# Performance work log

Measured on AMD Instinct MI355X. Metric: run time of the kernel, lower is better.

The kernel has to match this reference:

```python
import numpy as np
import jax, jax.numpy as jnp
from jax import lax

D_MODEL = 1024
BATCH = 4
SEQ = 8192
DEPTH = 2

SSD_HEADS = 8
SSD_HEAD_DIM = 64
SSD_INNER = SSD_HEADS * SSD_HEAD_DIM
SSD_GROUPS = 2
SSD_STATE = 128
SSD_CONV = 4
SSD_CHUNK = 128
SSD_XBC = SSD_INNER + 2 * SSD_GROUPS * SSD_STATE
RET_HEADS = 4
RET_QK_DIM = 64
RET_V_DIM = 128
RET_CHUNK = 128
MLA_HEADS = 8
MLA_Q_LORA = 256
MLA_KV_LORA = 128
MLA_NOPE = 64
MLA_ROPE = 32
MLA_V = 64
ATTN_BLOCK = 128
GLA_HEADS = 4
GLA_K_DIM = 64
GLA_V_DIM = 128
GLA_GATE_RANK = 16
GLA_GATE_NORM = 16.0
GLA_CHUNK = 64
N_BRANCHES = 4
BRANCH_WIDTH = 512
D_FF = 4 * D_MODEL
ROPE_THETA = 10000.0
RMS_EPS = 1e-6
MAX_POS_OFFSET = 4096
IN_WIDTH = (SSD_INNER + SSD_XBC + SSD_HEADS
            + RET_HEADS * (2 * RET_QK_DIM + 2 * RET_V_DIM)
            + MLA_Q_LORA + MLA_KV_LORA + MLA_ROPE
            + GLA_HEADS * (2 * GLA_K_DIM + 2 * GLA_V_DIM) + GLA_GATE_RANK
            + N_BRANCHES * D_MODEL)


def rms_norm(x, g, eps=RMS_EPS):
    xf = x.astype(jnp.float32)
    y = xf * lax.rsqrt(jnp.mean(xf * xf, axis=-1, keepdims=True) + eps)
    return (y * g.astype(jnp.float32)).astype(x.dtype)


def rope(x, positions):
    half = x.shape[-1] // 2
    inv_freq = ROPE_THETA ** (-jnp.arange(half, dtype=jnp.float32) / half)
    ang = positions.astype(jnp.float32)[:, :, None, None] * inv_freq
    cos, sin = jnp.cos(ang), jnp.sin(ang)
    xf = x.astype(jnp.float32)
    x1, x2 = xf[..., :half], xf[..., half:]
    return jnp.concatenate([x1 * cos - x2 * sin, x2 * cos + x1 * sin], axis=-1).astype(x.dtype)


def causal_depthwise_conv(x, w, b):
    k = w.shape[0]
    y = lax.conv_general_dilated(x, w[:, None, :], window_strides=(1,), padding=[(k - 1, 0)],
                                 dimension_numbers=('NWC', 'WIO', 'NWC'),
                                 feature_group_count=x.shape[-1])
    return y + b


def scalar_decay_chunked(q, k, v, log_g, chunk):
    b, l, h, n = q.shape
    p = v.shape[-1]
    nc = l // chunk
    qc = q.reshape(b, nc, chunk, h, n)
    kc = k.reshape(b, nc, chunk, h, n)
    vc = v.reshape(b, nc, chunk, h, p)
    a = log_g.astype(jnp.float32).reshape(b, nc, chunk, h).transpose(0, 3, 1, 2)
    cum = jnp.cumsum(a, axis=-1)
    seg = cum[..., :, None] - cum[..., None, :]
    mask = jnp.tril(jnp.ones((chunk, chunk), dtype=bool))
    decay = jnp.exp(jnp.where(mask, seg, -jnp.inf))
    scores = jnp.einsum('bcihn,bcjhn->bhcij', qc, kc) * decay
    y_diag = jnp.einsum('bhcij,bcjhp->bcihp', scores, vc)
    decay_to_end = jnp.exp(cum[..., -1:] - cum)
    states = jnp.einsum('bcjhn,bhcj,bcjhp->bchpn', kc, decay_to_end, vc)
    chunk_decay = jnp.exp(cum[..., -1])

    def step(carry, inp):
        dec, st = inp
        return dec[:, :, None, None] * carry + st, carry

    init = jnp.zeros((b, h, p, n), states.dtype)
    _, prev = lax.scan(step, init, (jnp.moveaxis(chunk_decay, 2, 0), jnp.moveaxis(states, 1, 0)))
    prev = jnp.moveaxis(prev, 0, 1)
    y_off = jnp.einsum('bcihn,bchpn,bhci->bcihp', qc, prev, jnp.exp(cum))
    return (y_diag + y_off).reshape(b, l, h, p).astype(v.dtype)


def gla_chunked(q, k, v, log_g, chunk):
    b, l, h, dk = q.shape
    dv = v.shape[-1]
    nc = l // chunk
    qc = q.reshape(b, nc, chunk, h, dk)
    kc = k.reshape(b, nc, chunk, h, dk)
    vc = v.reshape(b, nc, chunk, h, dv)
    cum = jnp.cumsum(log_g.astype(jnp.float32).reshape(b, nc, chunk, h, dk), axis=2)
    total = cum[:, :, -1:]
    q_in = qc * jnp.exp(cum)
    k_in = kc * jnp.exp(-cum)
    mask = jnp.tril(jnp.ones((chunk, chunk), dtype=bool))
    scores = jnp.where(mask, jnp.einsum('bcihd,bcjhd->bchij', q_in, k_in), 0.0)
    o_intra = jnp.einsum('bchij,bcjhv->bcihv', scores, vc)
    k_st = kc * jnp.exp(total - cum)
    states = jnp.einsum('bcjhd,bcjhv->bchdv', k_st, vc)
    chunk_decay = jnp.exp(total[:, :, 0])

    def step(carry, inp):
        dec, st = inp
        return dec[..., None] * carry + st, carry

    init = jnp.zeros((b, h, dk, dv), states.dtype)
    _, prev = lax.scan(step, init, (jnp.moveaxis(chunk_decay, 1, 0), jnp.moveaxis(states, 1, 0)))
    prev = jnp.moveaxis(prev, 0, 1)
    o_inter = jnp.einsum('bcihd,bchdv->bcihv', q_in, prev)
    return (o_intra + o_inter).reshape(b, l, h, dv).astype(v.dtype)


def causal_attention_blocked(q, k, v, scale):
    b, l, h, d = q.shape
    dv = v.shape[-1]
    nb = l // ATTN_BLOCK
    qb = q.reshape(b, nb, ATTN_BLOCK, h, d).transpose(1, 0, 2, 3, 4)
    starts = jnp.arange(nb, dtype=jnp.int32) * ATTN_BLOCK
    kpos = jnp.arange(l, dtype=jnp.int32)

    def one_block(args):
        qi, s0 = args
        s = jnp.einsum('bqhd,bkhd->bhqk', qi, k, preferred_element_type=jnp.float32) * scale
        qpos = s0 + jnp.arange(ATTN_BLOCK, dtype=jnp.int32)
        s = jnp.where(kpos[None, :] <= qpos[:, None], s, -jnp.inf)
        pr = jax.nn.softmax(s, axis=-1).astype(v.dtype)
        return jnp.einsum('bhqk,bkhd->bqhd', pr, v)

    o = lax.map(one_block, (qb, starts))
    return o.transpose(1, 0, 2, 3, 4).reshape(b, l, h, dv)


def ssd_mixer(z, xbc, dt_raw, conv_w, conv_b, dt_bias, a_log, d_skip, norm_g):
    b, l, _ = z.shape
    xbc = jax.nn.silu(causal_depthwise_conv(xbc, conv_w, conv_b))
    xs, bm, cm = jnp.split(xbc, [SSD_INNER, SSD_INNER + SSD_GROUPS * SSD_STATE], axis=-1)
    xs = xs.reshape(b, l, SSD_HEADS, SSD_HEAD_DIM)
    rep = SSD_HEADS // SSD_GROUPS
    bm = jnp.repeat(bm.reshape(b, l, SSD_GROUPS, SSD_STATE), rep, axis=2)
    cm = jnp.repeat(cm.reshape(b, l, SSD_GROUPS, SSD_STATE), rep, axis=2)
    dt = jax.nn.softplus(dt_raw.astype(jnp.float32) + dt_bias.astype(jnp.float32))
    a = -jnp.exp(a_log.astype(jnp.float32))
    y = scalar_decay_chunked(cm, bm, xs * dt[..., None].astype(xs.dtype), dt * a, SSD_CHUNK)
    y = y + d_skip[:, None] * xs
    y = y.reshape(b, l, SSD_INNER) * jax.nn.silu(z)
    y = rms_norm(y.reshape(b, l, SSD_GROUPS, SSD_INNER // SSD_GROUPS),
                 norm_g.reshape(SSD_GROUPS, SSD_INNER // SSD_GROUPS))
    return y.reshape(b, l, SSD_INNER)


def retention_mixer(q, k, v, g, positions, norm_g):
    b, l, _ = q.shape
    q = rope(q.reshape(b, l, RET_HEADS, RET_QK_DIM), positions)
    k = rope(k.reshape(b, l, RET_HEADS, RET_QK_DIM), positions) * (RET_QK_DIM ** -0.5)
    v = v.reshape(b, l, RET_HEADS, RET_V_DIM)
    log_gamma = jnp.log1p(-jnp.exp2(-5.0 - jnp.arange(RET_HEADS, dtype=jnp.float32)))
    log_g = jnp.broadcast_to(log_gamma, (b, l, RET_HEADS))
    y = scalar_decay_chunked(q, k, v, log_g, RET_CHUNK)
    y = rms_norm(y, norm_g.reshape(RET_HEADS, RET_V_DIM)).reshape(b, l, RET_HEADS * RET_V_DIM)
    return y * jax.nn.silu(g)


def mla_mixer(c_q, c_kv, k_rope, positions, q_norm, w_uq, kv_norm, w_ukv):
    b, l, _ = c_q.shape
    q = (rms_norm(c_q, q_norm) @ w_uq).reshape(b, l, MLA_HEADS, MLA_NOPE + MLA_ROPE)
    q_nope, q_pe = q[..., :MLA_NOPE], rope(q[..., MLA_NOPE:], positions)
    kv = (rms_norm(c_kv, kv_norm) @ w_ukv).reshape(b, l, MLA_HEADS, MLA_NOPE + MLA_V)
    k_nope, v = kv[..., :MLA_NOPE], kv[..., MLA_NOPE:]
    k_pe = rope(k_rope[:, :, None, :], positions)
    q = jnp.concatenate([q_nope, q_pe], axis=-1)
    k = jnp.concatenate([k_nope, jnp.broadcast_to(k_pe, (b, l, MLA_HEADS, MLA_ROPE))], axis=-1)
    o = causal_attention_blocked(q, k, v, (MLA_NOPE + MLA_ROPE) ** -0.5)
    return o.reshape(b, l, MLA_HEADS * MLA_V)


def gla_mixer(q, k, v, gk_low, g, w_gk2, b_gk, norm_g):
    b, l, _ = q.shape
    q = q.reshape(b, l, GLA_HEADS, GLA_K_DIM) * (GLA_K_DIM ** -0.5)
    k = k.reshape(b, l, GLA_HEADS, GLA_K_DIM)
    v = v.reshape(b, l, GLA_HEADS, GLA_V_DIM)
    log_g = jax.nn.log_sigmoid((gk_low @ w_gk2 + b_gk).astype(jnp.float32)) / GLA_GATE_NORM
    o = gla_chunked(q, k, v, log_g.reshape(b, l, GLA_HEADS, GLA_K_DIM), GLA_CHUNK)
    o = rms_norm(o, norm_g.reshape(GLA_HEADS, GLA_V_DIM)).reshape(b, l, GLA_HEADS * GLA_V_DIM)
    return o * jax.nn.silu(g)


def hybrid_layer(x, positions, w_in, b_gate, ssd_conv_w, ssd_conv_b, ssd_dt_bias, ssd_a_log, ssd_d,
                 ssd_norm, ret_norm, mla_q_norm, mla_w_uq, mla_kv_norm, mla_w_ukv, gla_w_gk2, gla_b_gk,
                 gla_norm, w_branch, w_out, norm_pre_mix, norm_post_mix, norm_pre_mlp, norm_post_mlp,
                 w_mlp_in, w_mlp_out):
    b, l, _ = x.shape
    h = rms_norm(x, norm_pre_mix)
    sizes = (SSD_INNER, SSD_XBC, SSD_HEADS,
             RET_HEADS * RET_QK_DIM, RET_HEADS * RET_QK_DIM, RET_HEADS * RET_V_DIM, RET_HEADS * RET_V_DIM,
             MLA_Q_LORA, MLA_KV_LORA, MLA_ROPE,
             GLA_HEADS * GLA_K_DIM, GLA_HEADS * GLA_K_DIM, GLA_HEADS * GLA_V_DIM, GLA_GATE_RANK,
             GLA_HEADS * GLA_V_DIM, N_BRANCHES * D_MODEL)
    idx = [int(s) for s in np.cumsum(sizes)[:-1]]
    (z, xbc, dt_raw, rq, rk, rv, rg, cq, ckv, kr,
     gq, gk, gv, ggk, gg, gate_logits) = jnp.split(h @ w_in, idx, axis=-1)

    y_ssd = ssd_mixer(z, xbc, dt_raw, ssd_conv_w, ssd_conv_b, ssd_dt_bias, ssd_a_log, ssd_d, ssd_norm)
    y_ret = retention_mixer(rq, rk, rv, rg, positions, ret_norm)
    y_mla = mla_mixer(cq, ckv, kr, positions, mla_q_norm, mla_w_uq, mla_kv_norm, mla_w_ukv)
    y_gla = gla_mixer(gq, gk, gv, ggk, gg, gla_w_gk2, gla_b_gk, gla_norm)

    ys = jnp.stack([y_ssd, y_ret, y_mla, y_gla], axis=2)
    branches = jnp.einsum('blnw,nwd->blnd', ys, w_branch)
    gates = jax.nn.sigmoid((gate_logits + b_gate).astype(jnp.float32)).astype(x.dtype)
    merged = jnp.sum(gates.reshape(b, l, N_BRANCHES, D_MODEL) * branches, axis=2)
    x = x + rms_norm(merged @ w_out, norm_post_mix)

    u = jnp.square(jax.nn.relu(rms_norm(x, norm_pre_mlp) @ w_mlp_in))
    return x + rms_norm(u @ w_mlp_out, norm_post_mlp)


def setup_inputs(seed: int = 0) -> dict:
    key = jax.random.key(seed)
    ks = jax.random.split(key, 32)
    f32 = jnp.float32
# ... rest of the reference not shown
```

## Files before the change

### kernel.hip

```cpp
#include <hip/hip_runtime.h>
#include <hip/hip_cooperative_groups.h>
#include <cstdio>
#include <cstdint>
namespace cg = cooperative_groups;
#define DI __device__ __forceinline__
__device__ __forceinline__ int otid() { int t = (int)threadIdx.x; asm volatile("" : "+v"(t)); return t; }
__device__ __forceinline__ int obid() { int b = (int)blockIdx.x; asm volatile("" : "+s"(b)); return b; }
__device__ __forceinline__ unsigned char* ows(unsigned char* w) { asm volatile("" : "+s"(w)); return w; }
namespace pg8 {
#define PG8_LAS __attribute__((address_space(3)))
typedef unsigned short bf16_t;
typedef short bf16x8 __attribute__((ext_vector_type(8)));
typedef float f32x4 __attribute__((ext_vector_type(4)));
typedef unsigned u32x4 __attribute__((ext_vector_type(4)));
constexpr int BM = 256, BK = 64, HALF = 128, HTB = HALF * BK * 2  , STAGE_BYTES = 8 * HTB, NXCD = 8, WGM = 8;

__host__ __device__ __forceinline__ int lds_byte(int r, int c) { const int st = (r >> 4) * 2 + (c >> 5), rr = r & 15, cc = c & 31, ob = rr * 64 + cc * 2; return st * 1024 + (ob ^ (((ob >> 9) & 1) << 5)); }
__host__ __device__ __forceinline__ void stage_rc(int b, int& R, int& C) { const int st = b / 1024, sb = b % 1024, swz = sb ^ (((sb >> 9) & 1) << 5); R = (st >> 1) * 16 + swz / 64; C = (st & 1) * 32 + (swz % 64) / 2; }
__host__ __device__ __forceinline__ int perm32(int rho) { const int n = rho >> 4, i = rho & 15; return 8 * (i >> 2) + 4 * n + (i & 3); }

struct Unit { int pm, pn; };
struct Gemm { const bf16_t* A; const bf16_t* Bt; int M, N, K, lda, ldb; };

struct StaticOrder {
// ... 339 lines not shown
    }
}
DI void phase_norm_res(const KP& p, int hf, const float* xin_base, const float* g1, const float* g2) {
    const int lane = otid() & 63, gw = obid() * 8 + (otid() >> 6), NGW = gridDim.x * 8;
    const float* xin = xin_base + (size_t)hf * TH * DM; float* xo = p.out + (size_t)hf * TH * DM;
    const bf16_t* tb = (const bf16_t*)(ows(p.ws) + WS_T); bf16_t* hn = (bf16_t*)(ows(p.ws) + WS_HN);
    for (int r = gw; r < TH; r += NGW) {
        const u32x2* tr = (const u32x2*)(tb + (size_t)r * DM) + lane; f32x4 tv[4]; float s = 0.f;
#pragma unroll
        for (int j = 0; j < 4; ++j) { const u32x2 w = tr[64 * j]; tv[j][0] = bflo(w.x); tv[j][1] = bfhi(w.x); tv[j][2] = bflo(w.y); tv[j][3] = bfhi(w.y);
            s += (tv[j][0] * tv[j][0] + tv[j][1] * tv[j][1]) + (tv[j][2] * tv[j][2] + tv[j][3] * tv[j][3]); }
        const float rs = rsqrtf(wave_sum(s) * (1.f / DM) + EPS);
        const f32x4* xr = (const f32x4*)(xin + (size_t)r * DM) + lane; f32x4* orow = (f32x4*)(xo + (size_t)r * DM) + lane; float s2 = 0.f;
#pragma unroll
        for (int j = 0; j < 4; ++j) { const f32x4 gg = ((const f32x4*)g1)[lane + 64 * j]; const f32x4 xv = xr[64 * j];
            tv[j] = xv + tv[j] * rs * gg; orow[64 * j] = tv[j];
            s2 += (tv[j][0] * tv[j][0] + tv[j][1] * tv[j][1]) + (tv[j][2] * tv[j][2] + tv[j][3] * tv[j][3]); }
        if (g2) {
            const float rs2 = rsqrtf(wave_sum(s2) * (1.f / DM) + EPS);
            u32x2* o = (u32x2*)(hn + (size_t)r * DM) + lane;
#pragma unroll
            for (int j = 0; j < 4; ++j) { const f32x4 gg = ((const f32x4*)g2)[lane + 64 * j]; u32x2 w; w.x = pk2(tv[j][0] * rs2 * gg[0], tv[j][1] * rs2 * gg[1]); w.y = pk2(tv[j][2] * rs2 * gg[2], tv[j][3] * rs2 * gg[3]); o[64 * j] = w; }
        }
    }
}

DI float ret_loggamma(int h) { return log1pf(-exp2f(-5.0f - (float)h)); }
DI void phase_prep(const KP& p, int ly, int hf) {
    const int tid = otid(), lane = tid & 63, wv = tid >> 6;
    const int gt = obid() * 512 + tid, NT = gridDim.x * 512, gw = obid() * 8 + wv, NGW = gridDim.x * 8;
    bf16_t* proj = (bf16_t*)(ows(p.ws) + WS_PROJ); bf16_t* xbcc = (bf16_t*)(ows(p.ws) + WS_XBCC);
    { const float* cw = p.conv_w + (size_t)ly * 4 * 1024; const float* cb = p.conv_b + (size_t)ly * 1024;
      for (int i = gt; i < TH * 128; i += NT) { const int t = i >> 7, c8 = (i & 127) * 8, l = t & (SEQL - 1);
        float a[8];
#pragma unroll
        for (int e = 0; e < 8; ++e) a[e] = cb[c8 + e];
#pragma unroll
        for (int j = 0; j < 4; ++j) { if (l - 3 + j >= 0) { float xv[8]; unpack8(*(const u32x4*)(proj + (size_t)(t - 3 + j) * NP + C_XBC + c8), xv);
#pragma unroll
            for (int e = 0; e < 8; ++e) a[e] += cw[j * 1024 + c8 + e] * xv[e]; } }
#pragma unroll
        for (int e = 0; e < 8; ++e) a[e] = silu_f(a[e]);
        *(u32x4*)(xbcc + (size_t)t * 1024 + c8) = pack8(a); } }
    { float* dtT = (float*)(ows(p.ws) + WS_DTT); float* cumT = (float*)(ows(p.ws) + WS_CUMT);
      for (int it = gw; it < (TH / 64) * 8; it += NGW) { const int ch = it >> 3, h = it & 7, t = ch * 64 + lane;
        const float dt = softplus_f(bf2f(proj[(size_t)t * NP + C_DT + h]) + p.dt_bias[ly * 8 + h]);
        float a = -__expf(p.a_log[ly * 8 + h]) * dt;
#pragma unroll
        for (int o = 1; o < 64; o <<= 1) { const float y = __shfl_up(a, o); if (lane >= o) a += y; }
        dtT[(size_t)h * TH + t] = dt; cumT[(size_t)h * TH + t] = a; } }
    { const f32x2* rr = (const f32x2*)(ows(p.ws) + WS_ROPER) + (size_t)hf * TH * 32;
      for (int i = gt; i < TH * 32; i += NT) { const int t = i >> 5, r = i & 31, which = r >> 4, h = (r >> 2) & 3, g = r & 3;
        bf16_t* base = proj + (size_t)t * NP + (which ? C_RK : C_RQ) + h * 64 + 8 * g; const float sc = which ? 0.125f : 1.0f;
        float x1[8], x2[8], o1[8], o2[8]; unpack8(*(const u32x4*)base, x1); unpack8(*(const u32x4*)(base + 32), x2);
#pragma unroll
        for (int e = 0; e < 8; ++e) { const f32x2 cs = rr[(size_t)t * 32 + 8 * g + e]; o1[e] = (x1[e] * cs.x - x2[e] * cs.y) * sc; o2[e] = (x2[e] * cs.x + x1[e] * cs.y) * sc; }
        *(u32x4*)base = pack8(o1); *(u32x4*)(base + 32) = pack8(o2); } }
    { const f32x2* rm = (const f32x2*)(ows(p.ws) + WS_ROPEM) + (size_t)hf * TH * 16;
      for (int i = gt; i < TH * 2; i += NT) { const int t = i >> 1, g = i & 1; bf16_t* base = proj + (size_t)t * NP + C_KR + 8 * g;
        float x1[8], x2[8], o1[8], o2[8]; unpack8(*(const u32x4*)base, x1); unpack8(*(const u32x4*)(base + 16), x2);
#pragma unroll
        for (int e = 0; e < 8; ++e) { const f32x2 cs = rm[(size_t)t * 16 + 8 * g + e]; o1[e] = x1[e] * cs.x - x2[e] * cs.y; o2[e] = x2[e] * cs.x + x1[e] * cs.y; }
        *(u32x4*)base = pack8(o1); *(u32x4*)(base + 16) = pack8(o2); } }
    { float* rsq = (float*)(ows(p.ws) + WS_RSQ); float* rskv = (float*)(ows(p.ws) + WS_RSKV);
      for (int it = gw; it < TH / 2; it += NGW) { const int row = it * 2 + (lane >> 5); float xv[8]; unpack8(*(const u32x4*)(proj + (size_t)row * NP + C_CQ + 8 * (lane & 31)), xv);
        float s = 0.f;
#pragma unroll
        for (int e = 0; e < 8; ++e) s += xv[e] * xv[e];
        s = half_sum32(s); if ((lane & 31) == 0) rsq[row] = rsqrtf(s * (1.f / 256.f) + EPS); }
      for (int it = gw; it < TH / 4; it += NGW) { const int row = it * 4 + (lane >> 4); float xv[8]; unpack8(*(const u32x4*)(proj + (size_t)row * NP + C_CKV + 8 * (lane & 15)), xv);
        float s = 0.f;
#pragma unroll
        for (int e = 0; e < 8; ++e) s += xv[e] * xv[e];
#pragma unroll
        for (int o = 1; o < 16; o <<= 1) s += __shfl_xor(s, o);
        if ((lane & 15) == 0) rskv[row] = rsqrtf(s * (1.f / 128.f) + EPS); } }
    { float* gtot = (float*)(ows(p.ws) + WS_GTOT); const float* w2 = p.w_gk2 + (size_t)ly * 16 * 256; const float* bb = p.b_gk + ly * 256;
      for (int it = gw; it < (TH / 64) * 4; it += NGW) { const int ch = it >> 2, h = it & 3, c = h * 64 + lane;
        float w[16];
#pragma unroll
        for (int r = 0; r < 16; ++r) w[r] = w2[r * 256 + c];
        const float b0 = bb[c]; float run = 0.f;
        for (int j = 0; j < 64; ++j) { const size_t t = (size_t)ch * 64 + j; bf16_t* row = proj + t * NP;
            float gl[16]; unpack8(*(const u32x4*)(row + C_GGK), gl); unpack8(*(const u32x4*)(row + C_GGK + 8), gl + 8);
            float xg = b0;
#pragma unroll
            for (int r = 0; r < 16; ++r) xg += gl[r] * w[r];
            run += logsigmoid_f(xg) * (1.0f / 16.0f);
            const float e = __expf(run);
            row[C_GQ + c] = f2bf(bf2f(row[C_GQ + c]) * 0.125f * e);
            row[C_GK + c] = f2bf(bf2f(row[C_GK + c]) / e); }
        gtot[(size_t)ch * 256 + c] = run; } }
}

template <int MIX> struct MixC { static constexpr int H = MIX == 0 ? 8 : 4, DK = MIX == 0 ? 128 : 64, DV = MIX == 0 ? 64 : 128; };
constexpr int LS = 72;
template <int MIX> DI bf16_t* st_base(const KP& p) { return (bf16_t*)(ows(p.ws) + (MIX == 0 ? WS_ST0 : MIX == 1 ? WS_ST1 : WS_ST2)); }
template <int MIX> DI const bf16_t* v_src(const KP& p, int h, size_t t) {
    return MIX == 0 ? (const bf16_t*)(ows(p.ws) + WS_XBCC) + t * 1024 + h * 64 : (const bf16_t*)(ows(p.ws) + WS_PROJ) + t * NP + (MIX == 1 ? C_RV : C_GV) + h * 128; }
template <int MIX> DI const bf16_t* k_src(const KP& p, int h, size_t t) {
    return MIX == 0 ? (const bf16_t*)(ows(p.ws) + WS_XBCC) + t * 1024 + 512 + (h >> 2) * 128 : (const bf16_t*)(ows(p.ws) + WS_PROJ) + t * NP + (MIX == 1 ? C_RK : C_GK) + h * 64; }
template <int MIX> DI const bf16_t* q_src(const KP& p, int h, size_t t) {
    return MIX == 0 ? (const bf16_t*)(ows(p.ws) + WS_XBCC) + t * 1024 + 768 + (h >> 2) * 128 : (const bf16_t*)(ows(p.ws) + WS_PROJ) + t * NP + (MIX == 1 ? C_RQ : C_GQ) + h * 64; }
template <int W, class SRC, class SCL> DI void stage_T(LAS bf16_t* img, int tid, SRC src, SCL scl) {
#pragma unroll
    for (int i = 0; i < W / 64; ++i) { const int idx = tid + 512 * i, tok = idx / (W / 8), ch = 8 * (idx % (W / 8));
        float v[8]; unpack8(*(const u32x4*)(src(tok) + ch), v); const float s = scl(tok);
#pragma unroll
        for (int e = 0; e < 8; ++e) img[(ch + e) * LS + tok] = f2bf(v[e] * s); }
}
template <int MIX> DI void pass1_item(const KP& p, int item, LAS unsigned char* lds) {
    constexpr int H = MixC<MIX>::H, DK = MixC<MIX>::DK, DV = MixC<MIX>::DV;
    const int tid = otid(), lane = tid & 63, wv = tid >> 6, l32 = lane & 31, hi = lane >> 5;
    const int c = item & 127, h = (item >> 7) % H, b = item / (128 * H); const size_t t0 = (size_t)b * SEQL + c * 64;
    LAS bf16_t* VtL = (LAS bf16_t*)lds; LAS bf16_t* KtL = VtL + DV * LS;
    const float* dtT = (const float*)(ows(p.ws) + WS_DTT) + (size_t)h * TH; const float* cumT = (const float*)(ows(p.ws) + WS_CUMT) + (size_t)h * TH;
    const float clast = MIX == 0 ? cumT[t0 + 63] : 0.f, lgam = MIX == 1 ? ret_loggamma(h) : 0.f;
    stage_T<DV>(VtL, tid, [&](int tok) { return v_src<MIX>(p, h, t0 + tok); },
                [&](int tok) { return MIX == 0 ? dtT[t0 + tok] * __expf(clast - cumT[t0 + tok]) : MIX == 1 ? __expf((float)(63 - tok) * lgam) : 1.0f; });
    stage_T<DK>(KtL, tid, [&](int tok) { return k_src<MIX>(p, h, t0 + tok); }, [&](int) { return 1.0f; });
    __syncthreads();
    constexpr int NTN = DK / 32; const int mv = wv / NTN, nk = wv % NTN;
    f32x16 acc = zero16();
#pragma unroll
    for (int ks = 0; ks < 4; ++ks) { const bf16x8 a = *(const LAS bf16x8*)(VtL + (32 * mv + l32) * LS + 16 * ks + 8 * hi), bq = *(const LAS bf16x8*)(KtL + (32 * nk + l32) * LS + 16 * ks + 8 * hi);
        acc = MFMA32(a, bq, acc); }
    bf16_t* St = st_base<MIX>(p) + (size_t)item * (DV * DK);
#pragma unroll
    for (int r = 0; r < 16; ++r) St[(32 * mv + crow(r, hi)) * DK + 32 * nk + l32] = f2bf(acc[r]);
    __syncthreads();
}
DI void phase_scan(const KP& p) {
    const int NT = gridDim.x * 512;
    for (int i = obid() * 512 + otid(); i < 131072; i += NT) {
        int mix, r = i; if (r < 65536) mix = 0; else if (r < 98304) { mix = 1; r -= 65536; } else { mix = 2; r -= 98304; }
        const int bh = r >> 12, e = r & 4095; const int H = mix == 0 ? 8 : 4, DKh = mix == 0 ? 64 : 32;
        const int b = bh / H, h = bh % H, dkp = e % DKh;
        unsigned* S = (unsigned*)(ows(p.ws) + (mix == 0 ? WS_ST0 : mix == 1 ? WS_ST1 : WS_ST2)) + (size_t)bh * 128 * 4096 + e;
        const float* cumT = (const float*)(ows(p.ws) + WS_CUMT) + (size_t)h * TH + (size_t)b * SEQL;
        const f32x2* gt = (const f32x2*)((const float*)(ows(p.ws) + WS_GTOT) + (size_t)b * NCH * 256 + h * 64) + dkp;
        const float dret = __expf(64.f * ret_loggamma(h));
        float r0 = 0.f, r1 = 0.f;
        for (int c0 = 0; c0 < NCH; c0 += 8) {
            unsigned v[8]; float d0[8], d1[8];
#pragma unroll
            for (int k = 0; k < 8; ++k) { v[k] = S[(size_t)(c0 + k) * 4096];
                if (mix == 0) { d0[k] = __expf(cumT[(c0 + k) * 64 + 63]); d1[k] = d0[k]; }
                else if (mix == 1) { d0[k] = dret; d1[k] = dret; }
                else { const f32x2 g = gt[(size_t)(c0 + k) * 128]; d0[k] = __expf(g.x); d1[k] = __expf(g.y); } }
#pragma unroll
            for (int k = 0; k < 8; ++k) { S[(size_t)(c0 + k) * 4096] = pk2(r0, r1);
                if (mix == 2) { r0 = d0[k] * (r0 + bflo(v[k])); r1 = d1[k] * (r1 + bfhi(v[k])); } else { r0 = d0[k] * r0 + bflo(v[k]); r1 = d1[k] * r1 + bfhi(v[k]); } }
        }
    }
}
template <int MIX> DI void pass3_item(const KP& p, int ly, int item, LAS unsigned char* lds) {
    constexpr int H = MixC<MIX>::H, DK = MixC<MIX>::DK, DV = MixC<MIX>::DV; constexpr bool SEG = MIX != 2;
    const int tid = otid(), lane = tid & 63, wv = tid >> 6, l32 = lane & 31, hi = lane >> 5;
    const int c = item & 127, h = (item >> 7) % H, b = item / (128 * H); const size_t t0 = (size_t)b * SEQL + c * 64;
    LAS bf16_t* PL = (LAS bf16_t*)lds; LAS bf16_t* VtL = PL + 64 * LS; LAS float* cumL = (LAS float*)(VtL + 128 * LS); LAS float* ssqL = cumL + 64;
    const float* dtT = (const float*)(ows(p.ws) + WS_DTT) + (size_t)h * TH; const float* cumT = (const float*)(ows(p.ws) + WS_CUMT) + (size_t)h * TH;
    stage_T<DV>(VtL, tid, [&](int tok) { return v_src<MIX>(p, h, t0 + tok); }, [&](int tok) { return MIX == 0 ? dtT[t0 + tok] : 1.0f; });
    if (tid < 64) cumL[tid] = MIX == 0 ? cumT[t0 + tid] : MIX == 1 ? (float)(tid + 1) * ret_loggamma(h) : 0.f;
    __syncthreads();
    if (wv < 4) { const int ti = wv >> 1, tj = wv & 1;
        if (tj <= ti) { f32x16 acc = zero16(); const bf16_t* qp = q_src<MIX>(p, h, t0 + 32 * ti + l32) + 8 * hi; const bf16_t* kp = k_src<MIX>(p, h, t0 + 32 * tj + l32) + 8 * hi;
#pragma unroll
            for (int ks = 0; ks < DK / 16; ++ks) acc = MFMA32(*(const bf16x8*)(qp + 16 * ks), *(const bf16x8*)(kp + 16 * ks), acc);
            const int j = 32 * tj + l32; const float cj = cumL[j];
#pragma unroll
            for (int r = 0; r < 16; ++r) { const int i = 32 * ti + crow(r, hi); float v = acc[r]; if (SEG) v *= __expf(fminf(cumL[i] - cj, 0.f)); if (j > i) v = 0.f; PL[i * LS + j] = f2bf(v); } } }
    __syncthreads();
    constexpr int NTN = DV / 32; const int ti = wv / NTN, tn = wv % NTN; const bool act = wv < 2 * NTN;
    f32x16 acc = zero16();
    if (act) {
        const bf16_t* qp = q_src<MIX>(p, h, t0 + 32 * ti + l32) + 8 * hi; const bf16_t* sp = st_base<MIX>(p) + (size_t)item * (DV * DK) + (32 * tn + l32) * DK + 8 * hi;
#pragma unroll
        for (int ks = 0; ks < DK / 16; ++ks) acc = MFMA32(*(const bf16x8*)(qp + 16 * ks), *(const bf16x8*)(sp + 16 * ks), acc);
        if (SEG) {
#pragma unroll
            for (int r = 0; r < 16; ++r) acc[r] *= __expf(cumL[32 * ti + crow(r, hi)]); }
#pragma unroll
        for (int ks = 0; ks < 4; ++ks) { if (ks < 2 || ti == 1) { const bf16x8 a = *(const LAS bf16x8*)(PL + (32 * ti + l32) * LS + 16 * ks + 8 * hi), bq = *(const LAS bf16x8*)(VtL + (32 * tn + l32) * LS + 16 * ks + 8 * hi);
            acc = MFMA32(a, bq, acc); } }
    }
    bf16_t* ys = (bf16_t*)(ows(p.ws) + WS_YS); const bf16_t* proj = (const bf16_t*)(ows(p.ws) + WS_PROJ); const int dv = 32 * tn + l32;
    if (MIX == 0) {
        if (act) { const bf16_t* xbcc = (const bf16_t*)(ows(p.ws) + WS_XBCC); float* ssq = (float*)(ows(p.ws) + WS_SSQ); const float dsk = p.ssd_d[ly * 8 + h];
#pragma unroll
            for (int r = 0; r < 16; ++r) { const size_t t = t0 + 32 * ti + crow(r, hi);
                float y = acc[r] + dsk * bf2f(xbcc[t * 1024 + h * 64 + dv]); y *= silu_f(bf2f(proj[t * NP + C_Z + h * 64 + dv]));
                const float s = half_sum32(y * y); if (l32 == 0) ssq[t * 16 + h * 2 + tn] = s;
                ys[t * 2048 + h * 64 + dv] = f2bf(y); } }
    } else {
#pragma unroll
        for (int r = 0; r < 16; ++r) { const float s = half_sum32(acc[r] * acc[r]); if (l32 == 0) ssqL[tn * 64 + 32 * ti + crow(r, hi)] = s; }
        __syncthreads();
        const float ng = (MIX == 1 ? p.ret_norm : p.gla_norm)[ly * 512 + h * 128 + dv];
#pragma unroll
        for (int r = 0; r < 16; ++r) { const int i = 32 * ti + crow(r, hi); const size_t t = t0 + i;
            const float tot = (ssqL[i] + ssqL[64 + i]) + (ssqL[128 + i] + ssqL[192 + i]); const float rs = rsqrtf(tot * (1.f / 128.f) + EPS);
            const float g = bf2f(proj[t * NP + (MIX == 1 ? C_RG : C_GG) + h * 128 + dv]);
            ys[t * 2048 + (MIX == 1 ? 512 : 1536) + h * 128 + dv] = f2bf(acc[r] * rs * ng * silu_f(g)); }
    }
    __syncthreads();
}

constexpr int KLS = 104, VLS = 72, ATT_KB = 64 * KLS * 2  , ATT_VB = 64 * VLS * 2  , ATT_BUF = ATT_KB + ATT_VB;
DI void attn_unit(const KP& p, int b, int h, int qb, LAS unsigned char* lds) {
    const int tid = otid(), lane = tid & 63, wv = tid >> 6, l32 = lane & 31, hi = lane >> 5;
    const bf16_t* QM = (const bf16_t*)(ows(p.ws) + WS_QM); const bf16_t* KN = (const bf16_t*)(ows(p.ws) + WS_KN); const bf16_t* VT = (const bf16_t*)(ows(p.ws) + WS_VT);
    const bf16_t* proj = (const bf16_t*)(ows(p.ws) + WS_PROJ); bf16_t* ys = (bf16_t*)(ows(p.ws) + WS_YS);
    const size_t tb = (size_t)b * SEQL; const int qloc0 = 256 * qb + 32 * wv, qloc = qloc0 + l32; const size_t tq = tb + qloc;
    bf16x8 qf[6];
#pragma unroll
    for (int s = 0; s < 6; ++s) qf[s] = *(const bf16x8*)(QM + tq * 768 + h * 96 + 16 * s + 8 * hi);
    f32x16 o0 = zero16(), o1 = zero16(); float mrun = -INFINITY, lsum = 0.f;
    const int nkt = 4 * qb + 4;
    const int k0key = tid / 12, k0c = tid % 12, k1id = tid + 512, k1key = k1id / 12, k1c = k1id % 12; const bool k1v = k1id < 768; const int vd = tid >> 3, vc = tid & 7;
    u32x4 rk0, rk1, rv;
#define ATT_LOAD(kt) do { const size_t tk = tb + 64 * (kt); \
        rk0 = (k0c < 8) ? *(const u32x4*)(KN + (tk + k0key) * 512 + h * 64 + 8 * k0c) : *(const u32x4*)(proj + (tk + k0key) * NP + C_KR + 8 * (k0c - 8)); \
        if (k1v) rk1 = (k1c < 8) ? *(const u32x4*)(KN + (tk + k1key) * 512 + h * 64 + 8 * k1c) : *(const u32x4*)(proj + (tk + k1key) * NP + C_KR + 8 * (k1c - 8)); \
        rv = *(const u32x4*)(VT + (size_t)(h * 64 + vd) * TH + tk + 8 * vc); } while (0)
#define ATT_STORE(buf) do { LAS unsigned char* B_ = lds + (buf) * ATT_BUF; \
        *(LAS u32x4*)(B_ + (k0key * KLS + 8 * k0c) * 2) = rk0; if (k1v) *(LAS u32x4*)(B_ + (k1key * KLS + 8 * k1c) * 2) = rk1; \
        *(LAS u32x4*)(B_ + ATT_KB + (vd * VLS + 8 * vc) * 2) = rv; } while (0)
    ATT_LOAD(0); ATT_STORE(0); __syncthreads();
    for (int kt = 0; kt < nkt; ++kt) {
        if (kt + 1 < nkt) ATT_LOAD(kt + 1);
        if (64 * kt <= qloc0 + 31) {
            const LAS bf16_t* KL = (const LAS bf16_t*)(lds + (kt & 1) * ATT_BUF); const LAS bf16_t* VL = (const LAS bf16_t*)(lds + (kt & 1) * ATT_BUF + ATT_KB);
            f32x16 s0 = zero16(), s1 = zero16();
#pragma unroll
            for (int s = 0; s < 6; ++s) { const bf16x8 ka = *(const LAS bf16x8*)(KL + l32 * KLS + 16 * s + 8 * hi), kb = *(const LAS bf16x8*)(KL + (32 + l32) * KLS + 16 * s + 8 * hi);
                s0 = MFMA32(ka, qf[s], s0); s1 = MFMA32(kb, qf[s], s1); }
            if (64 * kt + 63 > qloc0) {
#pragma unroll
                for (int r = 0; r < 16; ++r) { const int key = 64 * kt + crow(r, hi); if (key > qloc) s0[r] = -INFINITY; if (key + 32 > qloc) s1[r] = -INFINITY; } }
            float mx = fmaxf(s0[0], s1[0]);
#pragma unroll
            for (int r = 1; r < 16; ++r) mx = fmaxf(mx, fmaxf(s0[r], s1[r]));
            mx = fmaxf(mx, __shfl_xor(mx, 32));
            const float mnew = fmaxf(mrun, mx), alpha = exp2f(mrun - mnew); mrun = mnew;
            float ps = 0.f;
#pragma unroll
            for (int r = 0; r < 16; ++r) { s0[r] = exp2f(s0[r] - mnew); s1[r] = exp2f(s1[r] - mnew); ps += s0[r] + s1[r]; }
            lsum = lsum * alpha + ps;
#pragma unroll
            for (int r = 0; r < 16; ++r) { o0[r] *= alpha; o1[r] *= alpha; }
#pragma unroll
            for (int st = 0; st < 2; ++st)
#pragma unroll
                for (int t2 = 0; t2 < 2; ++t2) { u32x4 pw;
                    if (st == 0) { pw.x = pk2(s0[8 * t2], s0[8 * t2 + 1]); pw.y = pk2(s0[8 * t2 + 2], s0[8 * t2 + 3]); pw.z = pk2(s0[8 * t2 + 4], s0[8 * t2 + 5]); pw.w = pk2(s0[8 * t2 + 6], s0[8 * t2 + 7]); }
                    else { pw.x = pk2(s1[8 * t2], s1[8 * t2 + 1]); pw.y = pk2(s1[8 * t2 + 2], s1[8 * t2 + 3]); pw.z = pk2(s1[8 * t2 + 4], s1[8 * t2 + 5]); pw.w = pk2(s1[8 * t2 + 6], s1[8 * t2 + 7]); }
                    const bf16x8 pb = __builtin_bit_cast(bf16x8, pw); const int kof = 32 * st + 16 * t2 + 4 * hi;
                    { const u32x2 a0 = *(const LAS u32x2*)(VL + l32 * VLS + kof), a1 = *(const LAS u32x2*)(VL + l32 * VLS + kof + 8); u32x4 aw; aw.x = a0.x; aw.y = a0.y; aw.z = a1.x; aw.w = a1.y;
                      o0 = MFMA32(__builtin_bit_cast(bf16x8, aw), pb, o0); }
                    { const u32x2 a0 = *(const LAS u32x2*)(VL + (32 + l32) * VLS + kof), a1 = *(const LAS u32x2*)(VL + (32 + l32) * VLS + kof + 8); u32x4 aw; aw.x = a0.x; aw.y = a0.y; aw.z = a1.x; aw.w = a1.y;
                      o1 = MFMA32(__builtin_bit_cast(bf16x8, aw), pb, o1); } }
        }
        if (kt + 1 < nkt) ATT_STORE((kt + 1) & 1);
        __syncthreads();
    }
#undef ATT_LOAD
#undef ATT_STORE
    const float inv = 1.0f / (lsum + __shfl_xor(lsum, 32));
    bf16_t* op = ys + tq * 2048 + 1024 + h * 64 + 4 * hi;
#pragma unroll
    for (int g = 0; g < 4; ++g) { u32x2 w; w.x = pk2(o0[4 * g] * inv, o0[4 * g + 1] * inv); w.y = pk2(o0[4 * g + 2] * inv, o0[4 * g + 3] * inv); *(u32x2*)(op + 8 * g) = w;
        u32x2 w1; w1.x = pk2(o1[4 * g] * inv, o1[4 * g + 1] * inv); w1.y = pk2(o1[4 * g + 2] * inv, o1[4 * g + 3] * inv); *(u32x2*)(op + 32 + 8 * g) = w1; }
}

DI void phase_mla_fix(const KP& p, int hf, LAS unsigned char* lds) {
    const int tid = otid(), gt = obid() * 512 + tid, NT = gridDim.x * 512;
    bf16_t* QM = (bf16_t*)(ows(p.ws) + WS_QM); const bf16_t* KVR = (const bf16_t*)(ows(p.ws) + WS_KVR); bf16_t* KN = (bf16_t*)(ows(p.ws) + WS_KN); bf16_t* VT = (bf16_t*)(ows(p.ws) + WS_VT);
    const float* rsq = (const float*)(ows(p.ws) + WS_RSQ); const float* rskv = (const float*)(ows(p.ws) + WS_RSKV);
    const f32x2* rm = (const f32x2*)(ows(p.ws) + WS_ROPEM) + (size_t)hf * TH * 16;
    const float QSC = 0.14724445f;
    for (int i = gt; i < TH * 80; i += NT) { const int t = i / 80, r = i % 80, h = r / 10, g = r % 10; bf16_t* base = QM + (size_t)t * 768 + h * 96; const float sc = rsq[t] * QSC;
        if (g < 8) { float x[8]; unpack8(*(const u32x4*)(base + 8 * g), x);
#pragma unroll
            for (int e = 0; e < 8; ++e) x[e] *= sc;
            *(u32x4*)(base + 8 * g) = pack8(x); }
        else { const int gg = g - 8; float x1[8], x2[8], o1[8], o2[8]; unpack8(*(const u32x4*)(base + 64 + 8 * gg), x1); unpack8(*(const u32x4*)(base + 80 + 8 * gg), x2);
#pragma unroll
            for (int e = 0; e < 8; ++e) { const f32x2 cs = rm[(size_t)t * 16 + 8 * gg + e]; o1[e] = (x1[e] * cs.x - x2[e] * cs.y) * sc; o2[e] = (x2[e] * cs.x + x1[e] * cs.y) * sc; }
            *(u32x4*)(base + 64 + 8 * gg) = pack8(o1); *(u32x4*)(base + 80 + 8 * gg) = pack8(o2); } }
    for (int i = gt; i < TH * 64; i += NT) { const int t = i >> 6, h = (i >> 3) & 7, g = i & 7; float x[8]; unpack8(*(const u32x4*)(KVR + (size_t)t * 1024 + h * 128 + 8 * g), x); const float sc = rskv[t];
#pragma unroll
        for (int e = 0; e < 8; ++e) x[e] *= sc;
        *(u32x4*)(KN + (size_t)t * 512 + h * 64 + 8 * g) = pack8(x); }
    LAS bf16_t* img = (LAS bf16_t*)lds;
    for (int it = obid(); it < (TH / 64) * 8; it += gridDim.x) { const int tile = it >> 3, h = it & 7; const size_t t0 = (size_t)tile * 64; const int tok = tid >> 3, ch = 8 * (tid & 7);
        float x[8]; unpack8(*(const u32x4*)(KVR + (t0 + tok) * 1024 + h * 128 + 64 + ch), x); const float sc = rskv[t0 + tok];
#pragma unroll
        for (int e = 0; e < 8; ++e) img[(ch + e) * LS + tok] = f2bf(x[e] * sc);
        __syncthreads();
        *(u32x4*)(VT + (size_t)(h * 64 + tok) * TH + t0 + ch) = *(const LAS u32x4*)(img + tok * LS + ch);
        __syncthreads(); }
}

constexpr int LDS_BYTES = pg8::STAGE_BYTES;
template <class Epi, bool SP2 = true> DI void run_gemm(LAS unsigned char* lds, const bf16_t* A, int lda, const bf16_t* Bt, int ldb, int M, int N, int K, const Epi& E) {
    asm volatile("" : "+s"(K));
    pg8::Gemm g{A, Bt, M, N, K, lda, ldb}; pg8::StaticOrder S; S.init(M, N, (int)gridDim.x, obid());
    pg8::gemm_phase<Epi, pg8::StaticOrder, true, SP2>(lds, g, S, E);
}
#define ws (ows(p.ws))
#define hn ((bf16_t*)(ws + WS_HN))
#define proj ((bf16_t*)(ws + WS_PROJ))
#define ys ((bf16_t*)(ws + WS_YS))
__global__ void __launch_bounds__(512, 2) mega_fwd(KP p) {
    extern __shared__ __attribute__((aligned(16))) unsigned char lds_raw[];
    LAS unsigned char* lds = (LAS unsigned char*)lds_raw;
    cg::grid_group grid = cg::this_grid();
    phase_rope_tables(p);
#pragma unroll 1
    for (int ly = 0; ly < NLAYER; ++ly) {
#pragma unroll 1
        for (int hf = 0; hf < 2; ++hf) {

#ifndef NO_WT
            if (hf == 0) { phase_weights(p, ly, lds); }
#endif

            phase_norm0(p, ly, hf);
            grid.sync();

#ifndef NO_G1
            { pg8::EpiStore<0> E{proj, NP, nullptr}; run_gemm(lds, hn, DM, (const bf16_t*)(ws + WS_WIN), DM, TH, NP, DM, E); }
#endif

            grid.sync();

#ifndef NO_PREP
            phase_prep(p, ly, hf);
#endif

            grid.sync();

#ifndef NO_GQ
            { pg8::EpiStore<0> E{(bf16_t*)(ws + WS_QM), 768, nullptr}; run_gemm(lds, proj + C_CQ, NP, (const bf16_t*)(ws + WS_WUQ), 256, TH, 768, 256, E); }
#endif


#ifndef NO_GKV
            { pg8::EpiStore<0> E{(bf16_t*)(ws + WS_KVR), 1024, nullptr}; run_gemm(lds, proj + C_CKV, NP, (const bf16_t*)(ws + WS_WUKV), 128, TH, 1024, 128, E); }
#endif

            __syncthreads();

#ifndef NO_PASS1
            for (int it = obid(); it < 4096; it += gridDim.x) { if (it < 2048) pass1_item<0>(p, it, lds); else if (it < 3072) pass1_item<1>(p, it - 2048, lds); else pass1_item<2>(p, it - 3072, lds); }
#endif

            grid.sync();

#ifndef NO_SCAN
            phase_scan(p);
            phase_mla_fix(p, hf, lds);
#endif

            grid.sync();

#ifndef NO_ATTN
            for (int it = obid(); it < 256; it += gridDim.x) { const int b = it >> 7, h = (it >> 4) & 7, qa = it & 15;
                attn_unit(p, b, h, 31 - qa, lds); attn_unit(p, b, h, qa, lds); }
#endif


#ifndef NO_PASS3
            for (int it = obid(); it < 4096; it += gridDim.x) { if (it < 2048) pass3_item<0>(p, ly, it, lds); else if (it < 3072) pass3_item<1>(p, ly, it - 2048, lds); else pass3_item<2>(p, ly, it - 3072, lds); }
#endif

            grid.sync();

#ifndef NO_GG
            { pg8::EpiStore<2> E{(bf16_t*)(ws + WS_GATES), 4096, p.b_gate + (size_t)ly * 4096}; run_gemm(lds, hn, DM, (const bf16_t*)(ws + WS_WG), DM, TH, 4096, DM, E); }
#endif

            grid.sync();

#ifndef NO_GM
            { bf16_t* mg = (bf16_t*)(ws + WS_MERGED); const bf16_t* G = (const bf16_t*)(ws + WS_GATES); const bf16_t* WB = (const bf16_t*)(ws + WS_WB); const float* ssq = (const float*)(ws + WS_SSQ);
              { pg8::EpiMerge E{mg, G, 0, ssq, 0, 1}; run_gemm(lds, ys, 2048, WB, 512, TH, DM, 256, E); }
              { pg8::EpiMerge E{mg, G, 0, ssq, 8, 0}; run_gemm(lds, ys + 256, 2048, WB + 256, 512, TH, DM, 256, E); }
#pragma unroll 1
              for (int br = 1; br < 4; ++br) { pg8::EpiMerge E{mg, G, br * 1024, nullptr, 0, 0}; run_gemm(lds, ys + br * 512, 2048, WB + (size_t)br * DM * 512, 512, TH, DM, 512, E); } }
#endif

            grid.sync();

#ifndef NO_GO
            { pg8::EpiStore<0> E{(bf16_t*)(ws + WS_T), DM, nullptr}; run_gemm(lds, (const bf16_t*)(ws + WS_MERGED), DM, (const bf16_t*)(ws + WS_WO), DM, TH, DM, DM, E); }
#endif

            grid.sync();
            phase_norm_res(p, hf, ly == 0 ? p.x : p.out, p.n_post_mix + ly * DM, p.n_pre_mlp + ly * DM);
            grid.sync();

#ifndef NO_G2
            { pg8::EpiStore<1> E{(bf16_t*)(ws + WS_U), DFF, nullptr}; run_gemm(lds, hn, DM, (const bf16_t*)(ws + WS_W1), DM, TH, DFF, DM, E); }
#endif

            grid.sync();

#ifndef NO_G3
            { pg8::EpiStore<0> E{(bf16_t*)(ws + WS_T), DM, nullptr}; run_gemm(lds, (const bf16_t*)(ws + WS_U), DFF, (const bf16_t*)(ws + WS_W2), DFF, TH, DM, DFF, E); }
#endif

            grid.sync();
            phase_norm_res(p, hf, p.out, p.n_post_mlp + ly * DM, nullptr);
            __syncthreads();
        }
    }
}

#undef ws
#undef hn
#undef proj
#undef ys
extern "C" void kernel_launch(void* const* d_in, const int* in_sizes, int n_in, void* d_out, int out_size, void* d_ws, size_t ws_size, hipStream_t stream) {
    static int grid_blocks = 0;
    if (grid_blocks == 0) {
        if (n_in != 26 || ws_size < WS_END) { fprintf(stderr, "kernel_launch: unexpected n_in %d or ws_size %zu (< %zu)\n", n_in, ws_size, (size_t)WS_END); grid_blocks = -1; return; }
        int dev = 0, cus = 0, per_cu = 0;
        hipGetDevice(&dev); hipDeviceGetAttribute(&cus, hipDeviceAttributeMultiprocessorCount, dev);
        if (hipFuncSetAttribute((const void*)mega_fwd, hipFuncAttributeMaxDynamicSharedMemorySize, LDS_BYTES) != hipSuccess) { fprintf(stderr, "kernel_launch: hipFuncSetAttribute failed\n"); grid_blocks = -1; return; }
        if (hipOccupancyMaxActiveBlocksPerMultiprocessor(&per_cu, (const void*)mega_fwd, 512, LDS_BYTES) != hipSuccess || per_cu < 1) { fprintf(stderr, "kernel_launch: occupancy query gave %d\n", per_cu); per_cu = 1; }
        (void)hipGetLastError();
        grid_blocks = cus * 1;
    }
    if (grid_blocks < 0) return;
    KP p{};
    const float** pf = (const float**)&p;
    p.x = (const float*)d_in[0]; p.pos = (const int*)d_in[1];
    p.w_in = (const float*)d_in[2]; p.b_gate = (const float*)d_in[3]; p.conv_w = (const float*)d_in[4]; p.conv_b = (const float*)d_in[5]; p.dt_bias = (const float*)d_in[6];
    p.a_log = (const float*)d_in[7]; p.ssd_d = (const float*)d_in[8]; p.ssd_norm = (const float*)d_in[9]; p.ret_norm = (const float*)d_in[10]; p.mla_q_norm = (const float*)d_in[11];
    p.w_uq = (const float*)d_in[12]; p.mla_kv_norm = (const float*)d_in[13]; p.w_ukv = (const float*)d_in[14]; p.w_gk2 = (const float*)d_in[15]; p.b_gk = (const float*)d_in[16];
    p.gla_norm = (const float*)d_in[17]; p.w_branch = (const float*)d_in[18]; p.w_out = (const float*)d_in[19]; p.n_pre_mix = (const float*)d_in[20]; p.n_post_mix = (const float*)d_in[21];
    p.n_pre_mlp = (const float*)d_in[22]; p.n_post_mlp = (const float*)d_in[23]; p.w_mlp_in = (const float*)d_in[24]; p.w_mlp_out = (const float*)d_in[25];
    p.out = (float*)d_out; p.ws = (unsigned char*)d_ws; (void)pf;
    void* args[] = {&p};
    hipError_t e = hipLaunchCooperativeKernel((const void*)mega_fwd, dim3(grid_blocks), dim3(512), args, LDS_BYTES, stream);
    if (e != hipSuccess) fprintf(stderr, "kernel_launch: cooperative launch failed: %s (grid %d)\n", hipGetErrorString(e), grid_blocks);
}
```

Measured before the change: 8.421 ms.

## Replace cooperative grid.sync with hierarchical per-XCD atomic barrier

Adds a custom two-level grid barrier: blocks first arrive on a counter for their own XCD, then one representative per XCD joins a top-level counter, and waiters spin on per-XCD generation words. All grid.sync calls except the first are replaced with it. The goal is to cut the cost of the many grid-wide synchronizations in the persistent megakernel by reducing cross-die atomic contention. In exchange it needs a memset of the barrier words before every launch and a small extra LDS slot, and it carries a timeout escape that could silently break ordering. It also adds DUP_* repetition macros that default to 1.

```diff
diff --git a/kernel.hip b/kernel.hip
--- a/kernel.hip
+++ b/kernel.hip
@@ -665,20 +665,106 @@
         __syncthreads(); }
 }
 
-constexpr int LDS_BYTES = pg8::STAGE_BYTES;
+#ifndef DUP_ATTN
+#define DUP_ATTN 1
+#endif
+#ifndef DUP_P1
+#define DUP_P1 1
+#endif
+#ifndef DUP_P3
+#define DUP_P3 1
+#endif
+#ifndef DUP_G
+#define DUP_G 1
+#endif
+#define XB_TMO      128
+#define XB_XCNT(j)  (256  + 64 * (j))
+#define XB_XSUB(j)  (1280 + 64 * (j))
+#define XB_XGEN(j)  (2304 + 64 * (j))
+#define XB_TOP      3328
+#define XB_TOPGEN   3392
+#define XCD_BAR_WORDS 3456
+#define XB_SPIN_CAP (1u << 18)
+
+__device__ __forceinline__ unsigned xb_ld(unsigned* p)              { return __hip_atomic_load(p, __ATOMIC_RELAXED, __HIP_MEMORY_SCOPE_AGENT); }
+__device__ __forceinline__ unsigned xb_add(unsigned* p, unsigned v) { return __hip_atomic_fetch_add(p, v, __ATOMIC_RELAXED, __HIP_MEMORY_SCOPE_AGENT); }
+__device__ __forceinline__ unsigned xb_xcc_id() { return (unsigned)__builtin_amdgcn_s_getreg((3 << 11) | 20) & 0xFu; }
+#define XB_SPIN(cond, bar) do { unsigned _sp = 0; while (cond) { __builtin_amdgcn_s_sleep(1); \
+    if ((++_sp & 255u) == 0u) { if (xb_ld(&(bar)[XB_TMO])) break; if (_sp > XB_SPIN_CAP) { atomicAdd(&(bar)[XB_TMO], 1u); break; } } } } while (0)
+
+struct XcdBarrier {
+    unsigned* bar; unsigned x;
+    volatile __attribute__((address_space(3))) unsigned* st;
+};
+
+__device__ __forceinline__ XcdBarrier xcd_barrier_post(unsigned* bar, volatile __attribute__((address_space(3))) unsigned* st) {
+    XcdBarrier b; b.bar = bar; b.x = xb_xcc_id(); b.st = st;
+    if (threadIdx.x == 0) (void)xb_add(&bar[XB_XCNT(b.x)], 1u);
+    return b;
+}
+__device__ __forceinline__ void xcd_barrier_complete(unsigned* bar, unsigned x, unsigned& nloc, unsigned& nx) {
+    const unsigned G = gridDim.x * gridDim.y * gridDim.z;
+    unsigned sum, cnt, mine, sp = 0u;
+    for (;;) {
+        sum = 0u; cnt = 0u; mine = 0u;
+#pragma unroll
+        for (unsigned j = 0; j < 16; ++j) { const unsigned c = xb_ld(&bar[XB_XCNT(j)]); sum += c; cnt += (c > 0u) ? 1u : 0u; mine = (j == x) ? c : mine; }
+        if (sum == G) break;
+        __builtin_amdgcn_s_sleep(1);
+        if ((++sp & 255u) == 0u) { if (xb_ld(&bar[XB_TMO])) break; if (sp > XB_SPIN_CAP) { atomicAdd(&bar[XB_TMO], 1u); break; } }
+    }
+    nloc = mine > 0u ? mine : 1u; nx = cnt > 0u ? cnt : 1u;
+}
+
+__device__ __forceinline__ void xcd_barrier(const XcdBarrier& b) {
+    asm volatile("s_waitcnt vmcnt(0)" ::: "memory");
+    __syncthreads();
+    if (threadIdx.x == 0) {
+        unsigned* bar = b.bar;
+        __builtin_amdgcn_s_waitcnt(0);
+        unsigned nloc = b.st[0], nx = b.st[1];
+        if (nloc == 0u) { xcd_barrier_complete(bar, b.x, nloc, nx); b.st[0] = nloc; b.st[1] = nx; }
+        const unsigned old = xb_add(&bar[XB_XSUB(b.x)], 1u);
+        const unsigned gen = old / nloc;
+        if (old + 1u == (gen + 1u) * nloc) {
+            __builtin_amdgcn_fence(__ATOMIC_RELEASE, "agent");
+            asm volatile("s_waitcnt vmcnt(0)" ::: "memory");
+            const unsigned og = xb_add(&bar[XB_TOP], 1u);
+            const unsigned tg = og / nx;
+            if (og + 1u == (tg + 1u) * nx) xb_add(&bar[XB_TOPGEN], 1u);
+            else XB_SPIN(xb_ld(&bar[XB_TOPGEN]) == tg, bar);
+            __builtin_amdgcn_fence(__ATOMIC_ACQUIRE, "agent");
+            xb_add(&bar[XB_XGEN(b.x)], 1u);
+            asm volatile("s_waitcnt vmcnt(0)" ::: "memory");
+        } else {
+            XB_SPIN(xb_ld(&bar[XB_XGEN(b.x)]) == gen, bar);
+            __builtin_amdgcn_fence(__ATOMIC_ACQUIRE, "agent");
+            asm volatile("s_waitcnt vmcnt(0)" ::: "memory");
+        }
+    }
+    __syncthreads();
+}
+
+
+constexpr int LDS_BYTES = pg8::STAGE_BYTES + 64;
+constexpr size_t WS_BAR = WS_END, WS_BAR_BYTES = 16384, WS_TOTAL = WS_END + WS_BAR_BYTES;
 template <class Epi, bool SP2 = true> DI void run_gemm(LAS unsigned char* lds, const bf16_t* A, int lda, const bf16_t* Bt, int ldb, int M, int N, int K, const Epi& E) {
     asm volatile("" : "+s"(K));
     pg8::Gemm g{A, Bt, M, N, K, lda, ldb}; pg8::StaticOrder S; S.init(M, N, (int)gridDim.x, obid());
     pg8::gemm_phase<Epi, pg8::StaticOrder, true, SP2>(lds, g, S, E);
 }
-#define ws (ows(p.ws))
-#define hn ((bf16_t*)(ws + WS_HN))
-#define proj ((bf16_t*)(ws + WS_PROJ))
-#define ys ((bf16_t*)(ws + WS_YS))
+#define wsb (ows(p.ws))
+#define hn ((bf16_t*)(wsb + WS_HN))
+#define proj ((bf16_t*)(wsb + WS_PROJ))
+#define ys ((bf16_t*)(wsb + WS_YS))
 __global__ void __launch_bounds__(512, 2) mega_fwd(KP p) {
     extern __shared__ __attribute__((aligned(16))) unsigned char lds_raw[];
     LAS unsigned char* lds = (LAS unsigned char*)lds_raw;
     cg::grid_group grid = cg::this_grid();
+    { volatile LAS unsigned* st0 = (volatile LAS unsigned*)(lds + pg8::STAGE_BYTES); if (threadIdx.x < 16) st0[threadIdx.x] = 0u; __syncthreads(); }
+    XcdBarrier xbar = xcd_barrier_post((unsigned*)(p.ws + WS_BAR), (volatile LAS unsigned*)(lds + pg8::STAGE_BYTES));
+    bool first_seam = true;
+#define GSYNC() do { if (first_seam) { grid.sync(); first_seam = false; } else xcd_barrier(xbar); } while (0)
     phase_rope_tables(p);
 #pragma unroll 1
     for (int ly = 0; ly < NLAYER; ++ly) {
@@ -690,105 +776,120 @@
 #endif
 
             phase_norm0(p, ly, hf);
-            grid.sync();
+            GSYNC();
 
 #ifndef NO_G1
-            { pg8::EpiStore<0> E{proj, NP, nullptr}; run_gemm(lds, hn, DM, (const bf16_t*)(ws + WS_WIN), DM, TH, NP, DM, E); }
-#endif
-
-            grid.sync();
+for (int dup_ = 0; dup_ < DUP_G; ++dup_) {
+            { pg8::EpiStore<0> E{proj, NP, nullptr}; run_gemm(lds, hn, DM, (const bf16_t*)(wsb + WS_WIN), DM, TH, NP, DM, E); }
+}
+
+#endif
+
+            GSYNC();
 
 #ifndef NO_PREP
             phase_prep(p, ly, hf);
 #endif
 
-            grid.sync();
+            GSYNC();
 
 #ifndef NO_GQ
-            { pg8::EpiStore<0> E{(bf16_t*)(ws + WS_QM), 768, nullptr}; run_gemm(lds, proj + C_CQ, NP, (const bf16_t*)(ws + WS_WUQ), 256, TH, 768, 256, E); }
+            { pg8::EpiStore<0> E{(bf16_t*)(wsb + WS_QM), 768, nullptr}; run_gemm(lds, proj + C_CQ, NP, (const bf16_t*)(wsb + WS_WUQ), 256, TH, 768, 256, E); }
 #endif
 
 
 #ifndef NO_GKV
-            { pg8::EpiStore<0> E{(bf16_t*)(ws + WS_KVR), 1024, nullptr}; run_gemm(lds, proj + C_CKV, NP, (const bf16_t*)(ws + WS_WUKV), 128, TH, 1024, 128, E); }
+            { pg8::EpiStore<0> E{(bf16_t*)(wsb + WS_KVR), 1024, nullptr}; run_gemm(lds, proj + C_CKV, NP, (const bf16_t*)(wsb + WS_WUKV), 128, TH, 1024, 128, E); }
 #endif
 
             __syncthreads();
 
 #ifndef NO_PASS1
+for (int dup_ = 0; dup_ < DUP_P1; ++dup_) {
             for (int it = obid(); it < 4096; it += gridDim.x) { if (it < 2048) pass1_item<0>(p, it, lds); else if (it < 3072) pass1_item<1>(p, it - 2048, lds); else pass1_item<2>(p, it - 3072, lds); }
-#endif
-
-            grid.sync();
+}
+
+#endif
+
+            GSYNC();
 
 #ifndef NO_SCAN
             phase_scan(p);
             phase_mla_fix(p, hf, lds);
 #endif
 
-            grid.sync();
+            GSYNC();
 
 #ifndef NO_ATTN
+for (int dup_ = 0; dup_ < DUP_ATTN; ++dup_) {
             for (int it = obid(); it < 256; it += gridDim.x) { const int b = it >> 7, h = (it >> 4) & 7, qa = it & 15;
                 attn_unit(p, b, h, 31 - qa, lds); attn_unit(p, b, h, qa, lds); }
+}
+
 #endif
 
 
 #ifndef NO_PASS3
+for (int dup_ = 0; dup_ < DUP_P3; ++dup_) {
             for (int it = obid(); it < 4096; it += gridDim.x) { if (it < 2048) pass3_item<0>(p, ly, it, lds); else if (it < 3072) pass3_item<1>(p, ly, it - 2048, lds); else pass3_item<2>(p, ly, it - 3072, lds); }
-#endif
-
-            grid.sync();
+}
+
+#endif
+
+            GSYNC();
 
 #ifndef NO_GG
-            { pg8::EpiStore<2> E{(bf16_t*)(ws + WS_GATES), 4096, p.b_gate + (size_t)ly * 4096}; run_gemm(lds, hn, DM, (const bf16_t*)(ws + WS_WG), DM, TH, 4096, DM, E); }
-#endif
-
-            grid.sync();
+            { pg8::EpiStore<2> E{(bf16_t*)(wsb + WS_GATES), 4096, p.b_gate + (size_t)ly * 4096}; run_gemm(lds, hn, DM, (const bf16_t*)(wsb + WS_WG), DM, TH, 4096, DM, E); }
+#endif
+
+            GSYNC();
 
 #ifndef NO_GM
-            { bf16_t* mg = (bf16_t*)(ws + WS_MERGED); const bf16_t* G = (const bf16_t*)(ws + WS_GATES); const bf16_t* WB = (const bf16_t*)(ws + WS_WB); const float* ssq = (const float*)(ws + WS_SSQ);
+            { bf16_t* mg = (bf16_t*)(wsb + WS_MERGED); const bf16_t* G = (const bf16_t*)(wsb + WS_GATES); const bf16_t* WB = (const bf16_t*)(wsb + WS_WB); const float* ssq = (const float*)(wsb + WS_SSQ);
               { pg8::EpiMerge E{mg, G, 0, ssq, 0, 1}; run_gemm(lds, ys, 2048, WB, 512, TH, DM, 256, E); }
               { pg8::EpiMerge E{mg, G, 0, ssq, 8, 0}; run_gemm(lds, ys + 256, 2048, WB + 256, 512, TH, DM, 256, E); }
 #pragma unroll 1
               for (int br = 1; br < 4; ++br) { pg8::EpiMerge E{mg, G, br * 1024, nullptr, 0, 0}; run_gemm(lds, ys + br * 512, 2048, WB + (size_t)br * DM * 512, 512, TH, DM, 512, E); } }
 #endif
 
-            grid.sync();
+            GSYNC();
 
 #ifndef NO_GO
-            { pg8::EpiStore<0> E{(bf16_t*)(ws + WS_T), DM, nullptr}; run_gemm(lds, (const bf16_t*)(ws + WS_MERGED), DM, (const bf16_t*)(ws + WS_WO), DM, TH, DM, DM, E); }
-#endif
-
-            grid.sync();
+            { pg8::EpiStore<0> E{(bf16_t*)(wsb + WS_T), DM, nullptr}; run_gemm(lds, (const bf16_t*)(wsb + WS_MERGED), DM, (const bf16_t*)(wsb + WS_WO), DM, TH, DM, DM, E); }
+#endif
+
+            GSYNC();
             phase_norm_res(p, hf, ly == 0 ? p.x : p.out, p.n_post_mix + ly * DM, p.n_pre_mlp + ly * DM);
-            grid.sync();
+            GSYNC();
 
 #ifndef NO_G2
-            { pg8::EpiStore<1> E{(bf16_t*)(ws + WS_U), DFF, nullptr}; run_gemm(lds, hn, DM, (const bf16_t*)(ws + WS_W1), DM, TH, DFF, DM, E); }
-#endif
-
-            grid.sync();
+for (int dup_ = 0; dup_ < DUP_G; ++dup_) {
+            { pg8::EpiStore<1> E{(bf16_t*)(wsb + WS_U), DFF, nullptr}; run_gemm(lds, hn, DM, (const bf16_t*)(wsb + WS_W1), DM, TH, DFF, DM, E); }
+}
+
+#endif
+
+            GSYNC();
 
 #ifndef NO_G3
-            { pg8::EpiStore<0> E{(bf16_t*)(ws + WS_T), DM, nullptr}; run_gemm(lds, (const bf16_t*)(ws + WS_U), DFF, (const bf16_t*)(ws + WS_W2), DFF, TH, DM, DFF, E); }
-#endif
-
-            grid.sync();
+            { pg8::EpiStore<0> E{(bf16_t*)(wsb + WS_T), DM, nullptr}; run_gemm(lds, (const bf16_t*)(wsb + WS_U), DFF, (const bf16_t*)(wsb + WS_W2), DFF, TH, DM, DFF, E); }
+#endif
+
+            GSYNC();
             phase_norm_res(p, hf, p.out, p.n_post_mlp + ly * DM, nullptr);
             __syncthreads();
         }
     }
 }
 
-#undef ws
+#undef wsb
 #undef hn
 #undef proj
 #undef ys
 extern "C" void kernel_launch(void* const* d_in, const int* in_sizes, int n_in, void* d_out, int out_size, void* d_ws, size_t ws_size, hipStream_t stream) {
     static int grid_blocks = 0;
     if (grid_blocks == 0) {
-        if (n_in != 26 || ws_size < WS_END) { fprintf(stderr, "kernel_launch: unexpected n_in %d or ws_size %zu (< %zu)\n", n_in, ws_size, (size_t)WS_END); grid_blocks = -1; return; }
+        if (n_in != 26 || ws_size < WS_TOTAL) { fprintf(stderr, "kernel_launch: unexpected n_in %d or ws_size %zu (< %zu)\n", n_in, ws_size, (size_t)WS_END); grid_blocks = -1; return; }
         int dev = 0, cus = 0, per_cu = 0;
         hipGetDevice(&dev); hipDeviceGetAttribute(&cus, hipDeviceAttributeMultiprocessorCount, dev);
         if (hipFuncSetAttribute((const void*)mega_fwd, hipFuncAttributeMaxDynamicSharedMemorySize, LDS_BYTES) != hipSuccess) { fprintf(stderr, "kernel_launch: hipFuncSetAttribute failed\n"); grid_blocks = -1; return; }
@@ -806,6 +907,7 @@
     p.gla_norm = (const float*)d_in[17]; p.w_branch = (const float*)d_in[18]; p.w_out = (const float*)d_in[19]; p.n_pre_mix = (const float*)d_in[20]; p.n_post_mix = (const float*)d_in[21];
     p.n_pre_mlp = (const float*)d_in[22]; p.n_post_mlp = (const float*)d_in[23]; p.w_mlp_in = (const float*)d_in[24]; p.w_mlp_out = (const float*)d_in[25];
     p.out = (float*)d_out; p.ws = (unsigned char*)d_ws; (void)pf;
+    if (hipMemsetAsync((char*)d_ws + WS_BAR, 0, WS_BAR_BYTES, stream) != hipSuccess) { fprintf(stderr, "kernel_launch: memset of barrier words failed\n"); return; }
     void* args[] = {&p};
     hipError_t e = hipLaunchCooperativeKernel((const void*)mega_fwd, dim3(grid_blocks), dim3(512), args, LDS_BYTES, stream);
     if (e != hipSuccess) fprintf(stderr, "kernel_launch: cooperative launch failed: %s (grid %d)\n", hipGetErrorString(e), grid_blocks);
```

Result: faster. 7.564 ms (-10.2%).
